# Kernel tuning notes

Measured on AMD Instinct MI355X. Metric: run time of the kernel, lower is better.

The kernel has to match this reference:

```python
"""Hybrid bidirectional encoder block (Griffin/Hawk-style parallel gated merge).

One trunk layer:
  u   = RMSNorm(h)
  z   = u @ W_in            single combined projection, columns partitioned into
                            [B_a | C_a | V_a | Q | K | V | gate_a | gate_b]
  y_a = W_out_a( B_a * dwconv3_centred( C_a * V_a ) )            short gated conv mixer
  y_b = W_o( windowed GQA(rope(Q), rope(K), V), +-128 tokens, per-head sink )
  h   = h + W_mix( sigmoid(gate_a) * y_a + sigmoid(gate_b) * y_b )
  h   = h + W_down( silu(a) * b ),  [a|b] = dwconv3_centred(RMSNorm(h) @ W_up) + bias
Final RMSNorm.

Inputs: x (BATCH, SEQ, D_MODEL) float32 plus per-layer parameters stacked on a
leading DEPTH axis. Output: (BATCH, SEQ, D_MODEL).
"""
import jax, jax.numpy as jnp
from jax import lax
import numpy as np

D_MODEL = 2048
BATCH = 1
SEQ = 16384
DEPTH = 1

D_CONV = D_MODEL // 2
CONV_WIDTH = 3
N_HEADS = 16
N_KV_HEADS = 4
HEAD_DIM = 64
D_ATTN = N_HEADS * HEAD_DIM
D_KV = N_KV_HEADS * HEAD_DIM
WINDOW = 128
BLOCK = 128
ROPE_THETA = 10000.0
N_BRANCH = 2
D_FF = 5632
EPS = 1e-6

SPLIT_SIZES = (D_CONV, D_CONV, D_CONV, D_ATTN, D_KV, D_KV, D_MODEL, D_MODEL)
SPLIT_POINTS = tuple(int(p) for p in np.cumsum(SPLIT_SIZES)[:-1])
D_IN_PROJ = int(sum(SPLIT_SIZES))


def rmsnorm(x, g):
    xf = x.astype(jnp.float32)
    y = xf * lax.rsqrt(jnp.mean(xf * xf, axis=-1, keepdims=True) + EPS)
    return (y * g.astype(jnp.float32)).astype(x.dtype)


def centred_dwconv3(x, w):
    xp = jnp.pad(x, ((0, 0), (1, 1), (0, 0)))
    return xp[:, :-2] * w[0] + xp[:, 1:-1] * w[1] + xp[:, 2:] * w[2]


def rope(x, seq_len):
    half = HEAD_DIM // 2
    inv_freq = ROPE_THETA ** (-jnp.arange(0, half, dtype=jnp.float32) / half)
    ang = jnp.arange(seq_len, dtype=jnp.float32)[:, None] * inv_freq[None, :]
    cos = jnp.cos(ang)[None, :, None, :]
    sin = jnp.sin(ang)[None, :, None, :]
    xf = x.astype(jnp.float32)
    x1, x2 = xf[..., :half], xf[..., half:]
    out = jnp.concatenate([x1 * cos - x2 * sin, x2 * cos + x1 * sin], axis=-1)
    return out.astype(x.dtype)


def banded_window_attention(q, k, v, sink):
    b, s = q.shape[0], q.shape[1]
    nb = s // BLOCK
    grp = N_HEADS // N_KV_HEADS
    qb = q.reshape(b, nb, BLOCK, N_KV_HEADS, grp, HEAD_DIM)
    pad = ((0, 0), (BLOCK, BLOCK), (0, 0), (0, 0))
    kp = jnp.pad(k, pad).reshape(b, nb + 2, BLOCK, N_KV_HEADS, HEAD_DIM)
    vp = jnp.pad(v, pad).reshape(b, nb + 2, BLOCK, N_KV_HEADS, HEAD_DIM)
    kb = jnp.concatenate([kp[:, :-2], kp[:, 1:-1], kp[:, 2:]], axis=2)
    vb = jnp.concatenate([vp[:, :-2], vp[:, 1:-1], vp[:, 2:]], axis=2)
    scale = HEAD_DIM ** -0.5
    scores = jnp.einsum('bnqkgd,bnskd->bnkgqs', qb, kb).astype(jnp.float32) * scale
    blk = jnp.arange(nb)[:, None, None]
    qpos = blk * BLOCK + jnp.arange(BLOCK)[None, :, None]
    kpos = (blk - 1) * BLOCK + jnp.arange(3 * BLOCK)[None, None, :]
    mask = (jnp.abs(kpos - qpos) <= WINDOW) & (kpos >= 0) & (kpos < s)
    scores = jnp.where(mask[None, :, None, None], scores, -jnp.inf)
    sk = sink.astype(jnp.float32).reshape(1, 1, N_KV_HEADS, grp, 1)
    m = jnp.maximum(jnp.max(scores, axis=-1), sk)
    p = jnp.exp(scores - m[..., None])
    denom = jnp.sum(p, axis=-1) + jnp.exp(sk - m)
    p = (p / denom[..., None]).astype(v.dtype)
    out = jnp.einsum('bnkgqs,bnskd->bnqkgd', p, vb)
    return out.reshape(b, s, N_HEADS, HEAD_DIM)


def setup_inputs(seed: int = 0) -> dict:
    key = jax.random.key(seed)
    ks = jax.random.split(key, 16)
    f32 = jnp.float32

    def nrm(k, shape, fan_in):
        return jax.random.normal(k, shape, f32) * (fan_in ** -0.5)

    x = jax.random.normal(ks[0], (BATCH, SEQ, D_MODEL), f32)
    return {
        "x": x,
        "norm_mix_g": 1.0 + 0.02 * jax.random.normal(ks[1], (DEPTH, D_MODEL), f32),
        "w_in": nrm(ks[2], (DEPTH, D_MODEL, D_IN_PROJ), D_MODEL),
        "b_gate": 0.02 * jax.random.normal(ks[3], (DEPTH, N_BRANCH * D_MODEL), f32),
        "conv_a_w": nrm(ks[4], (DEPTH, CONV_WIDTH, D_CONV), CONV_WIDTH),
        "w_out_a": nrm(ks[5], (DEPTH, D_CONV, D_MODEL), D_CONV),
        "sink_logits": 0.5 * jax.random.normal(ks[6], (DEPTH, N_HEADS), f32),
        "w_o_attn": nrm(ks[7], (DEPTH, D_ATTN, D_MODEL), D_ATTN),
        "w_mix_out": nrm(ks[8], (DEPTH, D_MODEL, D_MODEL), D_MODEL),
        "norm_ffn_g": 1.0 + 0.02 * jax.random.normal(ks[9], (DEPTH, D_MODEL), f32),
        "ffn_w_up": nrm(ks[10], (DEPTH, D_MODEL, 2 * D_FF), D_MODEL),
        "ffn_conv_w": nrm(ks[11], (DEPTH, CONV_WIDTH, 2 * D_FF), CONV_WIDTH),
        "ffn_conv_b": 0.02 * jax.random.normal(ks[12], (DEPTH, 2 * D_FF), f32),
        "ffn_w_down": nrm(ks[13], (DEPTH, D_FF, D_MODEL), D_FF),
        "norm_final_g": 1.0 + 0.02 * jax.random.normal(ks[14], (D_MODEL,), f32),
    }


def reference(x, norm_mix_g, w_in, b_gate, conv_a_w, w_out_a, sink_logits, w_o_attn,
              w_mix_out, norm_ffn_g, ffn_w_up, ffn_conv_w, ffn_conv_b, ffn_w_down,
              norm_final_g):
    b, s, _ = x.shape
    h = x
    for l in range(DEPTH):
        u = rmsnorm(h, norm_mix_g[l])
        z = u @ w_in[l]
        b_a, c_a, v_a, q, k, v, gl_a, gl_b = jnp.split(z, SPLIT_POINTS, axis=-1)
        y_a = (b_a * centred_dwconv3(c_a * v_a, conv_a_w[l])) @ w_out_a[l]
        q = rope(q.reshape(b, s, N_HEADS, HEAD_DIM), s)
        k = rope(k.reshape(b, s, N_KV_HEADS, HEAD_DIM), s)
        v = v.reshape(b, s, N_KV_HEADS, HEAD_DIM)
        att = banded_window_attention(q, k, v, sink_logits[l])
        y_b = att.reshape(b, s, D_ATTN) @ w_o_attn[l]
        g_a = jax.nn.sigmoid(gl_a + b_gate[l, :D_MODEL])
        g_b = jax.nn.sigmoid(gl_b + b_gate[l, D_MODEL:])
        h = h + (g_a * y_a + g_b * y_b) @ w_mix_out[l]
        u2 = rmsnorm(h, norm_ffn_g[l])
        up = centred_dwconv3(u2 @ ffn_w_up[l], ffn_conv_w[l]) + ffn_conv_b[l]
        a, gv = up[..., :D_FF], up[..., D_FF:]
        h = h + (jax.nn.silu(a) * gv) @ ffn_w_down[l]
    return rmsnorm(h, norm_final_g)
```

## Files before the change

### kernel.hip

```cpp
#include <hip/hip_runtime.h>
#include <hip/hip_cooperative_groups.h>
#include <cstdio>
#include <cstdint>
namespace cg = cooperative_groups;
#ifndef MK_N_LAUNCHES
#define MK_N_LAUNCHES 1
#endif

namespace pg8 {
#define PG8_LAS __attribute__((address_space(3)))
typedef unsigned short bf16_t;
typedef short bf16x8 __attribute__((ext_vector_type(8)));
typedef float f32x4 __attribute__((ext_vector_type(4)));
typedef unsigned u32x4 __attribute__((ext_vector_type(4)));
constexpr int BM = 256, BK = 64, HALF = 128, HTB = HALF * BK * 2  , STAGE_BYTES = 8 * HTB, NXCD = 8, WGM = 8;

__host__ __device__ __forceinline__ int lds_byte(int r, int c) { const int st = (r >> 4) * 2 + (c >> 5), rr = r & 15, cc = c & 31, ob = rr * 64 + cc * 2; return st * 1024 + (ob ^ (((ob >> 9) & 1) << 5)); }
__host__ __device__ __forceinline__ void stage_rc(int b, int& R, int& C) { const int st = b / 1024, sb = b % 1024, swz = sb ^ (((sb >> 9) & 1) << 5); R = (st >> 1) * 16 + swz / 64; C = (st & 1) * 32 + (swz % 64) / 2; }
__host__ __device__ __forceinline__ int perm32(int rho) { const int n = rho >> 4, i = rho & 15; return 8 * (i >> 2) + 4 * n + (i & 3); }

struct Unit { int pm, pn; };
struct Gemm { const bf16_t* A; const bf16_t* Bt; int M, N, K; };

struct StaticOrder {
    int nM, nN, nwg, G, c;
    __host__ __device__ void init(int M, int N, int G_, int c_) { nM = M / BM; nN = N / BM; nwg = nM * nN; G = G_; c = c_; }
    __host__ __device__ bool next(int i, Unit& u) const {
        const long L = (long)i * G + c; if (L >= nwg) return false;
        int wgid = (int)L; { const int q = nwg / NXCD, r = nwg % NXCD, xcd = wgid % NXCD, off = wgid / NXCD; wgid = (xcd < r ? xcd * (q + 1) : r * (q + 1) + (xcd - r) * q) + off; }
        const int nig = WGM * nN, gid = wgid / nig, fm = gid * WGM, gsz = (nM - fm) < WGM ? (nM - fm) : WGM;
        u.pm = fm + ((wgid % nig) % gsz); u.pn = (wgid % nig) / gsz; return true;
    }
    __device__ __forceinline__ const char* pa(const Gemm& g, const Unit& u, size_t tstep) const { return (const char*)g.A + (size_t)u.pm * tstep; }
    __device__ __forceinline__ const char* pb(const Gemm& g, const Unit& u, size_t tstep) const { return (const char*)g.Bt + (size_t)u.pn * tstep; }
    __device__ __forceinline__ void a_ready(const Unit&) const {}
    __device__ __forceinline__ void done(const Unit&) const {}
};

__device__ __forceinline__ unsigned cvt_pk_bf16(float lo, float hi) { unsigned r; asm volatile("v_cvt_pk_bf16_f32 %0, %1, %2" : "=v"(r) : "v"(lo), "v"(hi)); return r; }
typedef float f32x2 __attribute__((ext_vector_type(2)));
template <class Epi, class Sched, bool ALIGN_EPI = false, bool SP2 = false>
__device__ __forceinline__ void gemm_phase(PG8_LAS unsigned char* lds, const Gemm g, const Sched& S, const Epi& E) {
    const int tid = threadIdx.x, wid = __builtin_amdgcn_readfirstlane(tid >> 6), lane = tid & 63, wr = wid >> 2, wc = wid & 3, fr = lane & 15, fq = lane >> 4;
    const int K = g.K, nt = K / BK;
    unsigned voffA[2], voffB[2];
#pragma unroll
    for (int i = 0; i < 2; ++i) { int R, C; stage_rc(tid * 16 + i * 8192, R, C); const int Rb = Epi::PERM ? ((R & ~31) + perm32(R & 31)) : R;
        voffA[i] = (unsigned)(R * K + C) * 2u; voffB[i] = (unsigned)(Rb * K + C) * 2u; }
    const size_t kstep = (size_t)(BK * 2);
    const size_t hstep = (size_t)HALF * K * 2;
    const size_t tstep = 2 * hstep;
    const unsigned ldsw = (unsigned)wid * 1024u;
    const int aoff = lds_byte(wr * 64 + fr, fq * 8), boff = lds_byte(wc * 32 + fr, fq * 8);
#define PG8_SA(b, h) (((b) * 2 + (h)) * HTB)
#define PG8_SB(b, h) ((4 + (b) * 2 + (h)) * HTB)
#define PG8_STAGE(bufoff, gbase, voff) do { _Pragma("unroll") for (int _i = 0; _i < 2; ++_i) \
        __builtin_amdgcn_global_load_lds((const unsigned*)((const char*)(gbase) + (voff)[_i]), (PG8_LAS unsigned*)(lds + (bufoff) + ldsw + _i * 8192), 16, 0, 0); } while (0)
#define PG8_LDA(dst, b, h) do { _Pragma("unroll") for (int m = 0; m < 4; ++m) _Pragma("unroll") for (int k = 0; k < 2; ++k) dst[m][k] = *(const PG8_LAS bf16x8*)(lds + PG8_SA(b, h) + aoff + m * 2048 + k * 1024); } while (0)
#define PG8_LDB(dst, b, h) do { _Pragma("unroll") for (int n = 0; n < 2; ++n) _Pragma("unroll") for (int k = 0; k < 2; ++k) dst[n][k] = *(const PG8_LAS bf16x8*)(lds + PG8_SB(b, h) + boff + n * 2048 + k * 1024); } while (0)
#define PG8_MMA(ai, bj, At, Bt) do { __builtin_amdgcn_s_setprio(1); _Pragma("unroll") for (int m = 0; m < 4; ++m) _Pragma("unroll") for (int n = 0; n < 2; ++n) _Pragma("unroll") for (int k = 0; k < 2; ++k) \
        acc[ai][bj][m][n] = __builtin_amdgcn_mfma_f32_16x16x32_bf16(Bt[n][k], At[m][k], acc[ai][bj][m][n], 0, 0, 0); __builtin_amdgcn_s_setprio(0); } while (0)
#define PG8_WAIT_V(n) asm volatile("s_waitcnt vmcnt(" #n ")" ::: "memory")
#define PG8_WAIT_L(n) asm volatile("s_waitcnt lgkmcnt(" #n ")" ::: "memory")
#define PG8_BAR __builtin_amdgcn_s_barrier()
#define PG8_SCHED __builtin_amdgcn_sched_barrier(0)
    Unit cur, nxt; int ui = 0;
    if (!S.next(0, cur)) return;
    f32x4 acc[2][2][4][2];
#pragma unroll
    for (int a = 0; a < 2; ++a)
#pragma unroll
        for (int b = 0; b < 2; ++b)
#pragma unroll
            for (int m = 0; m < 4; ++m)
#pragma unroll
                for (int n = 0; n < 2; ++n) acc[a][b][m][n] = (f32x4){0.f, 0.f, 0.f, 0.f};
    bf16x8 At[4][2], B0[2][2], B1[2][2];
    const char* cA = S.pa(g, cur, tstep); const char* cB = S.pb(g, cur, tstep);
    S.a_ready(cur);
    if constexpr (SP2) {
        PG8_STAGE(PG8_SB(0, 0), cB, voffB); PG8_STAGE(PG8_SB(0, 1), cB + hstep, voffB); PG8_STAGE(PG8_SA(0, 0), cA, voffA); PG8_STAGE(PG8_SA(0, 1), cA + hstep, voffA);
        if (wr == 1) PG8_BAR;
        PG8_WAIT_V(2); PG8_BAR;
        PG8_STAGE(PG8_SB(1, 0), cB + kstep, voffB); PG8_STAGE(PG8_SA(1, 0), cA + kstep, voffA); PG8_STAGE(PG8_SB(1, 1), cB + hstep + kstep, voffB);
        PG8_WAIT_V(6); PG8_BAR;
    } else {
        PG8_STAGE(PG8_SB(0, 0), cB, voffB); PG8_STAGE(PG8_SA(0, 0), cA, voffA); PG8_STAGE(PG8_SB(0, 1), cB + hstep, voffB); PG8_STAGE(PG8_SA(0, 1), cA + hstep, voffA);
        if (wr == 1) PG8_BAR;
        PG8_WAIT_V(4); PG8_BAR;
        PG8_STAGE(PG8_SB(1, 0), cB + kstep, voffB); PG8_STAGE(PG8_SA(1, 0), cA + kstep, voffA); PG8_STAGE(PG8_SB(1, 1), cB + hstep + kstep, voffB);
        PG8_WAIT_V(6); PG8_BAR;
    }
    for (;;) {
        const bool has_next = S.next(ui + 1, nxt);
        const char* nA = has_next ? S.pa(g, nxt, tstep) : cA; const char* nB = has_next ? S.pb(g, nxt, tstep) : cB;
        for (int t = 0; t < nt; t += 2) {
            const bool last = (t == nt - 2);
            const char* a1 = cA + (size_t)(t + 1) * kstep;
            const char* a2 = last ? nA : cA + (size_t)(t + 2) * kstep; const char* b2 = last ? nB : cB + (size_t)(t + 2) * kstep;
            const char* a3 = a2 + kstep; const char* b3 = b2 + kstep;
            if (last && has_next) S.a_ready(nxt);
// ... 28 lines not shown
        if constexpr (ALIGN_EPI) { if (wr == 0) PG8_BAR; }
        if constexpr (!Epi::AFTER_DRAIN) { E(acc, cur, wr, wc, fr, fq); S.done(cur); }
        if (!has_next) break;
#pragma unroll
        for (int a = 0; a < 2; ++a)
#pragma unroll
            for (int b = 0; b < 2; ++b)
#pragma unroll
                for (int m = 0; m < 4; ++m)
#pragma unroll
                    for (int n = 0; n < 2; ++n) acc[a][b][m][n] = (f32x4){0.f, 0.f, 0.f, 0.f};
        cur = nxt; cA = nA; cB = nB; ++ui;
        if constexpr (ALIGN_EPI) { if (wr == 1) PG8_BAR; }
    }
    PG8_WAIT_V(0);
    if constexpr (!ALIGN_EPI) { if (wr == 0) PG8_BAR; }
    PG8_BAR;
    if constexpr (Epi::AFTER_DRAIN) { E.fused(acc, cur, wr, wc, fr, fq, lds, wid, lane); S.done(cur); }
#undef PG8_SA
#undef PG8_SB
#undef PG8_STAGE
#undef PG8_LDA
#undef PG8_LDB
#undef PG8_MMA
#undef PG8_WAIT_V
#undef PG8_WAIT_L
#undef PG8_BAR
#undef PG8_SCHED
}
}

using pg8::bf16_t; using pg8::bf16x8; using pg8::f32x4; using pg8::u32x4; using pg8::cvt_pk_bf16; using pg8::Unit; using pg8::Gemm;
#define LAS __attribute__((address_space(3)))
typedef float f32x16 __attribute__((ext_vector_type(16)));
typedef unsigned u32x2 __attribute__((ext_vector_type(2)));
constexpr int SEQ = 16384, DM = 2048, DCONV = 1024, NH = 16, NKV = 4, HD = 64, DATT = 1024, DFF = 5632, FFH = 2816;
constexpr int DIN = 8704;
constexpr int C_BA = 0, C_CA = 1024, C_VA = 2048, C_Q = 3072, C_K = 4096, C_V = 4352, C_GA = 4608, C_GB = 6656;
constexpr float EPS = 1e-6f;
constexpr float LOG2E = 1.4426950408889634f;
constexpr float QSCALE = 0.125f * 1.4426950408889634f;
constexpr int NWAVES = 8, NTHREADS = 512;
constexpr int LDS_BYTES = 147456;

constexpr size_t MiB = (size_t)1 << 20;
constexpr size_t WS_SSQ2 = 0, WS_SSQ3 = 65536, WS_RSTD1 = 131072;
constexpr size_t WS_COS = 1 * MiB, WS_SIN = 3 * MiB;
constexpr size_t WS_WUP = 6 * MiB, WS_WDOWN = 50 * MiB;
constexpr size_t WS_Z = 72 * MiB;
constexpr size_t WS_H1B = 72 * MiB;
constexpr size_t WS_VT = 344 * MiB;
constexpr size_t WS_XB = 352 * MiB, WS_MB = 352 * MiB;
constexpr size_t WS_WIN = 416 * MiB, WS_BT3 = 450 * MiB, WS_WMIX = 458 * MiB;
constexpr size_t WS_UPS = 136 * MiB;
constexpr size_t WS_ACT = 312 * MiB;
constexpr size_t WS_END = 488 * MiB;

__device__ __forceinline__ void unpack8(const u32x4 w, float (&f)[8]) {
    f[0] = __uint_as_float(w.x << 16); f[1] = __uint_as_float(w.x & 0xffff0000u);
    f[2] = __uint_as_float(w.y << 16); f[3] = __uint_as_float(w.y & 0xffff0000u);
    f[4] = __uint_as_float(w.z << 16); f[5] = __uint_as_float(w.z & 0xffff0000u);
    f[6] = __uint_as_float(w.w << 16); f[7] = __uint_as_float(w.w & 0xffff0000u);
}
__device__ __forceinline__ u32x4 pack8(const float (&f)[8]) {
    u32x4 w; w.x = cvt_pk_bf16(f[0], f[1]); w.y = cvt_pk_bf16(f[2], f[3]); w.z = cvt_pk_bf16(f[4], f[5]); w.w = cvt_pk_bf16(f[6], f[7]); return w;
}
__device__ __forceinline__ float sigmoidf_(float v) { return __builtin_amdgcn_rcpf(1.0f + __builtin_amdgcn_exp2f(-v * LOG2E)); }
__device__ __forceinline__ float wave_sum(float v) {
#pragma unroll
    for (int o = 1; o < 64; o <<= 1) v += __shfl_xor(v, o);
    return v;
}

struct Sched1 {
    pg8::StaticOrder so;
    __device__ void init(int G, int c) { so.init(SEQ, DIN, G, c); }
    __device__ bool next(int i, Unit& u) const { return so.next(i, u); }
    __device__ __forceinline__ const char* pa(const Gemm& g, const Unit& u, size_t tstep) const { return u.pn == 17 ? (const char*)g.Bt + (size_t)17 * tstep : (const char*)g.A + (size_t)u.pm * tstep; }
    __device__ __forceinline__ const char* pb(const Gemm& g, const Unit& u, size_t tstep) const { return u.pn == 17 ? (const char*)g.A + (size_t)u.pm * tstep : (const char*)g.Bt + (size_t)u.pn * tstep; }
    __device__ __forceinline__ void a_ready(const Unit&) const {}
    __device__ __forceinline__ void done(const Unit&) const {}
};
struct Sched3 {
    pg8::StaticOrder so;
    __device__ void init(int G, int c) { so.init(SEQ, DM, G, c); }
    __device__ bool next(int i, Unit& u) const { if (!so.next(i >> 1, u)) return false; if (i & 1) { u.pm += 64; u.pn += 8; } return true; }
    __device__ __forceinline__ const char* pa(const Gemm& g, const Unit& u, size_t tstep) const { return (const char*)g.A + (size_t)u.pm * tstep; }
    __device__ __forceinline__ const char* pb(const Gemm& g, const Unit& u, size_t tstep) const { return (const char*)g.Bt + (size_t)u.pn * tstep; }
    __device__ __forceinline__ void a_ready(const Unit&) const {}
    __device__ __forceinline__ void done(const Unit&) const {}
};

struct Epi1 {
    static constexpr bool PERM = true, AFTER_DRAIN = false;
    bf16_t* z; bf16_t* vT; const float* rstd1; const float* cosT; const float* sinT; const float* bgate;
    __device__ __forceinline__ void operator()(const f32x4 (&acc)[2][2][4][2], const Unit& u, int wr, int wc, int fr, int fq) const {
        if (u.pn == 17) {
#pragma unroll
            for (int bj = 0; bj < 2; ++bj) {
                const int tok0 = u.pm * 256 + bj * 128 + wc * 32 + 8 * fq;
                const f32x4 r0 = *(const f32x4*)(rstd1 + tok0), r1 = *(const f32x4*)(rstd1 + tok0 + 4);
#pragma unroll
                for (int ai = 0; ai < 2; ++ai)
#pragma unroll
                    for (int m = 0; m < 4; ++m) {
                        const int d = ai * 128 + wr * 64 + m * 16 + fr;
                        const f32x4 v0 = acc[ai][bj][m][0] * r0, v1 = acc[ai][bj][m][1] * r1;
                        u32x4 w; w.x = cvt_pk_bf16(v0[0], v0[1]); w.y = cvt_pk_bf16(v0[2], v0[3]); w.z = cvt_pk_bf16(v1[0], v1[1]); w.w = cvt_pk_bf16(v1[2], v1[3]);
                        *(u32x4*)(vT + (size_t)d * SEQ + tok0) = w;
                    }
            }
            return;
        }
        const int kind = u.pn < 12 ? 0 : (u.pn < 17 ? 1 : 2);
#pragma unroll
        for (int ai = 0; ai < 2; ++ai)
#pragma unroll
            for (int m = 0; m < 4; ++m) {
                const int row = u.pm * 256 + ai * 128 + wr * 64 + m * 16 + fr;
                const float rs = rstd1[row];
                bf16_t* zr = z + (size_t)row * DIN;
#pragma unroll
                for (int bj = 0; bj < 2; ++bj) {
                    const int col0 = u.pn * 256 + bj * 128 + wc * 32 + 8 * fq;
                    f32x4 v0 = acc[ai][bj][m][0] * rs, v1 = acc[ai][bj][m][1] * rs;
                    if (kind == 1) {
                        const int hb = col0 & ~63, G4 = ((col0 & 63) >> 3) * 4;
                        const f32x4 cs = *(const f32x4*)(cosT + (size_t)row * 32 + G4), sn = *(const f32x4*)(sinT + (size_t)row * 32 + G4);
                        f32x4 o0 = v0 * cs - v1 * sn, o1 = v1 * cs + v0 * sn;
                        if (u.pn < 16) { o0 = o0 * QSCALE; o1 = o1 * QSCALE; }
                        u32x2 w0, w1; w0.x = cvt_pk_bf16(o0[0], o0[1]); w0.y = cvt_pk_bf16(o0[2], o0[3]); w1.x = cvt_pk_bf16(o1[0], o1[1]); w1.y = cvt_pk_bf16(o1[2], o1[3]);
                        *(u32x2*)(zr + hb + G4) = w0; *(u32x2*)(zr + hb + 32 + G4) = w1;
                    } else {
                        if (kind == 2) {
                            const f32x4 b0 = *(const f32x4*)(bgate + (col0 - C_GA)), b1 = *(const f32x4*)(bgate + (col0 - C_GA) + 4);
                            v0 = v0 + b0; v1 = v1 + b1;
#pragma unroll
                            for (int j = 0; j < 4; ++j) { v0[j] = sigmoidf_(v0[j]); v1[j] = sigmoidf_(v1[j]); }
                        }
                        u32x4 w; w.x = cvt_pk_bf16(v0[0], v0[1]); w.y = cvt_pk_bf16(v0[2], v0[3]); w.z = cvt_pk_bf16(v1[0], v1[1]); w.w = cvt_pk_bf16(v1[2], v1[3]);
                        *(u32x4*)(zr + col0) = w;
                    }
                }
            }
    }
};
struct Epi3 {
    static constexpr bool PERM = true, AFTER_DRAIN = false;
    const bf16_t* z; bf16_t* P; bf16_t* mb;
    __device__ __forceinline__ void operator()(const f32x4 (&acc)[2][2][4][2], const Unit& u, int wr, int wc, int fr, int fq) const {
        const bool second = u.pm >= 64; const int pm = u.pm & 63, pn = u.pn & 7;
#pragma unroll
        for (int ai = 0; ai < 2; ++ai)
#pragma unroll
            for (int m = 0; m < 4; ++m) {
                const int row = pm * 256 + ai * 128 + wr * 64 + m * 16 + fr;
#pragma unroll
                for (int bj = 0; bj < 2; ++bj) {
                    const int col0 = pn * 256 + bj * 128 + wc * 32 + 8 * fq;
                    float g[8]; unpack8(*(const u32x4*)(z + (size_t)row * DIN + (second ? C_GB : C_GA) + col0), g);
                    float v[8];
#pragma unroll
                    for (int j = 0; j < 4; ++j) { v[j] = acc[ai][bj][m][0][j] * g[j]; v[4 + j] = acc[ai][bj][m][1][j] * g[4 + j]; }
                    if (second) {
                        float p[8]; unpack8(*(const u32x4*)(P + (size_t)row * DM + col0), p);
#pragma unroll
                        for (int j = 0; j < 8; ++j) v[j] += p[j];
                        *(u32x4*)(mb + (size_t)row * DM + col0) = pack8(v);
                    } else {
                        *(u32x4*)(P + (size_t)row * DM + col0) = pack8(v);
                    }
                }
            }
    }
};
struct EpiRes {
    static constexpr bool PERM = true, AFTER_DRAIN = false;
    const float* hin; float* hout; bf16_t* hb; float* ssq;
    __device__ __forceinline__ void operator()(const f32x4 (&acc)[2][2][4][2], const Unit& u, int wr, int wc, int fr, int fq) const {
#pragma unroll
        for (int ai = 0; ai < 2; ++ai)
#pragma unroll
            for (int m = 0; m < 4; ++m) {
                const int row = u.pm * 256 + ai * 128 + wr * 64 + m * 16 + fr;
                float ss = 0.f;
#pragma unroll
                for (int bj = 0; bj < 2; ++bj) {
                    const int col0 = u.pn * 256 + bj * 128 + wc * 32 + 8 * fq;
                    const size_t off = (size_t)row * DM + col0;
                    const f32x4 h0 = *(const f32x4*)(hin + off) + acc[ai][bj][m][0], h1 = *(const f32x4*)(hin + off + 4) + acc[ai][bj][m][1];
                    *(f32x4*)(hout + off) = h0; *(f32x4*)(hout + off + 4) = h1;
                    ss += (h0[0] * h0[0] + h0[1] * h0[1]) + (h0[2] * h0[2] + h0[3] * h0[3]) + (h1[0] * h1[0] + h1[1] * h1[1]) + (h1[2] * h1[2] + h1[3] * h1[3]);
                    if (hb) { u32x4 w; w.x = cvt_pk_bf16(h0[0], h0[1]); w.y = cvt_pk_bf16(h0[2], h0[3]); w.z = cvt_pk_bf16(h1[0], h1[1]); w.w = cvt_pk_bf16(h1[2], h1[3]); *(u32x4*)(hb + off) = w; }
                }
                ss += __shfl_xor(ss, 16); ss += __shfl_xor(ss, 32);
                if (fq == 0) unsafeAtomicAdd(ssq + row, ss);
            }
    }
};
struct Epi5 {
    static constexpr bool PERM = true, AFTER_DRAIN = false;
    bf16_t* ups; const float* ssq2;
    __device__ __forceinline__ void operator()(const f32x4 (&acc)[2][2][4][2], const Unit& u, int wr, int wc, int fr, int fq) const {
#pragma unroll
        for (int ai = 0; ai < 2; ++ai)
#pragma unroll
            for (int m = 0; m < 4; ++m) {
                const int row = u.pm * 256 + ai * 128 + wr * 64 + m * 16 + fr;
                const float rs = 1.0f / sqrtf(ssq2[row] * (1.0f / DM) + EPS);
#pragma unroll
                for (int bj = 0; bj < 2; ++bj) {
                    const int col0 = u.pn * 256 + bj * 128 + wc * 32 + 8 * fq;
                    const f32x4 v0 = acc[ai][bj][m][0] * rs, v1 = acc[ai][bj][m][1] * rs;
                    u32x4 w; w.x = cvt_pk_bf16(v0[0], v0[1]); w.y = cvt_pk_bf16(v0[2], v0[3]); w.z = cvt_pk_bf16(v1[0], v1[1]); w.w = cvt_pk_bf16(v1[2], v1[3]);
                    *(u32x4*)(ups + (size_t)row * (2 * FFH) + col0) = w;
                }
            }
    }
};

enum { RM_ID = 0, RM_WIN = 1, RM_UP = 2 };
template <int RM> __device__ __forceinline__ int rowmap(int n) {
    if (RM == RM_WIN) { if (n >= C_Q && n < C_V) { const int base = n & ~63, d = n & 63; return base + 8 * ((d & 31) >> 2) + 4 * (d >> 5) + (d & 3); } return n; }
    if (RM == RM_UP) { const int isgv = n >= DFF ? 1 : 0; const int cc = n - DFF * isgv; const int half = cc >= FFH ? 1 : 0; const int j = cc - FFH * half; return 2 * FFH * half + FFH * isgv + j; }
    return n;
}
template <int RM> __device__ __forceinline__ void p0_transpose_item(const float* W, const float* gk, int K, int N, bf16_t* WT, int row_off, LAS float* scr, int item, int lane) {
    const int nblk = N / 64, kb = item / nblk, nb = item - kb * nblk, k0 = 64 * kb, n0 = 64 * nb;
    const int r = lane >> 4, n4 = (lane & 15) * 4;
    f32x4 v[16];
#pragma unroll
    for (int i = 0; i < 16; ++i) v[i] = *(const f32x4*)(W + (size_t)(k0 + 4 * i + r) * N + n0 + n4);
#pragma unroll
    for (int i = 0; i < 16; ++i) {
        const int kk = 4 * i + r; f32x4 w = v[i]; if (gk) w = w * gk[k0 + kk];
        LAS float* d = scr + kk * 65 + n4; d[0] = w[0]; d[1] = w[1]; d[2] = w[2]; d[3] = w[3];
    }
    asm volatile("s_waitcnt lgkmcnt(0)" ::: "memory");
    const int c = lane & 7;
#pragma unroll
    for (int j = 0; j < 8; ++j) { const int n = (lane >> 3) + 8 * j; const LAS float* s = scr + (8 * c) * 65 + n;
        u32x4 o; o.x = cvt_pk_bf16(s[0 * 65], s[1 * 65]); o.y = cvt_pk_bf16(s[2 * 65], s[3 * 65]); o.z = cvt_pk_bf16(s[4 * 65], s[5 * 65]); o.w = cvt_pk_bf16(s[6 * 65], s[7 * 65]);
        *(u32x4*)(WT + (size_t)(row_off + rowmap<RM>(n0 + n)) * K + k0 + 8 * c) = o; }
    asm volatile("s_waitcnt lgkmcnt(0)" ::: "memory");
}

struct Args { const float* in[15]; float* out; unsigned char* ws; int ph_lo, ph_hi; };

__device__ __forceinline__ void phase_prologue(const Args& a, LAS unsigned char* lds, int tid, int lane, int wave, int vcu, int G) {
    unsigned char* ws = a.ws;
    LAS float* scr = (LAS float*)(lds + wave * 16640);
    const int gw = vcu * NWAVES + wave, NGW = G * NWAVES;
    constexpr int I_IN = (DM / 64) * (DIN / 64), I_OA = (DCONV / 64) * (DM / 64), I_OB = (DATT / 64) * (DM / 64), I_MIX = (DM / 64) * (DM / 64), I_UP = (DM / 64) * (2 * DFF / 64), I_DN = (DFF / 64) * (DM / 64);
    constexpr int NITEMS = I_IN + I_OA + I_OB + I_MIX + I_UP + I_DN;
    for (int it = gw; it < NITEMS; it += NGW) {
        int r = it;
        if (r < I_IN) { p0_transpose_item<RM_WIN>(a.in[2], a.in[1], DM, DIN, (bf16_t*)(ws + WS_WIN), 0, scr, r, lane); continue; } r -= I_IN;
        if (r < I_OA) { p0_transpose_item<RM_ID>(a.in[5], nullptr, DCONV, DM, (bf16_t*)(ws + WS_BT3), 0, scr, r, lane); continue; } r -= I_OA;
        if (r < I_OB) { p0_transpose_item<RM_ID>(a.in[7], nullptr, DATT, DM, (bf16_t*)(ws + WS_BT3), DM, scr, r, lane); continue; } r -= I_OB;
        if (r < I_MIX) { p0_transpose_item<RM_ID>(a.in[8], nullptr, DM, DM, (bf16_t*)(ws + WS_WMIX), 0, scr, r, lane); continue; } r -= I_MIX;
        if (r < I_UP) { p0_transpose_item<RM_UP>(a.in[10], a.in[9], DM, 2 * DFF, (bf16_t*)(ws + WS_WUP), 0, scr, r, lane); continue; } r -= I_UP;
        p0_transpose_item<RM_ID>(a.in[13], nullptr, DFF, DM, (bf16_t*)(ws + WS_WDOWN), 0, scr, r, lane);
    }
    const float* x = a.in[0]; bf16_t* xb = (bf16_t*)(ws + WS_XB); float* rstd1 = (float*)(ws + WS_RSTD1);
    for (int m = gw; m < SEQ; m += NGW) {
        const f32x4* xr = (const f32x4*)(x + (size_t)m * DM) + lane; f32x4 v[8]; float s = 0.f;
#pragma unroll
        for (int j = 0; j < 8; ++j) { v[j] = xr[64 * j]; s += (v[j][0] * v[j][0] + v[j][1] * v[j][1]) + (v[j][2] * v[j][2] + v[j][3] * v[j][3]); }
        s = wave_sum(s);
        u32x2* o8 = (u32x2*)(xb + (size_t)m * DM) + lane;
#pragma unroll
        for (int j = 0; j < 8; ++j) { u32x2 w; w.x = cvt_pk_bf16(v[j][0], v[j][1]); w.y = cvt_pk_bf16(v[j][2], v[j][3]); o8[64 * j] = w; }
        if (lane == 0) rstd1[m] = 1.0f / sqrtf(s * (1.0f / DM) + EPS);
    }
    const int gt = vcu * NTHREADS + tid, NGT = G * NTHREADS;
    float* cosT = (float*)(ws + WS_COS); float* sinT = (float*)(ws + WS_SIN);
    for (int idx = gt; idx < SEQ * 32; idx += NGT) {
// ... 76 lines not shown
        const LAS unsigned char* kp = lds + (32 * (sb + tl) + pi) * KROW + 16 * hi;
        f32x16 acc = (f32x16){0.f, 0.f, 0.f, 0.f, 0.f, 0.f, 0.f, 0.f, 0.f, 0.f, 0.f, 0.f, 0.f, 0.f, 0.f, 0.f};
#pragma unroll
        for (int ds = 0; ds < 4; ++ds) { const bf16x8 kf = *(const LAS bf16x8*)(kp + 32 * ds); acc = __builtin_amdgcn_mfma_f32_32x32x16_bf16(kf, qr[ds], acc, 0, 0, 0); }
        s[tl] = acc;
    }
    const float sinkl = sink[head] * LOG2E;
    float mx = sinkl;
    const int qpos = q0w + l31;
#pragma unroll
    for (int tl = 0; tl < 9; ++tl)
#pragma unroll
        for (int r = 0; r < 16; ++r) {
            const int kpos = q0w - 128 + 32 * tl + 16 * (r >> 3) + 8 * hi + (r & 7);
            const int dlt = kpos - qpos;
            const bool ok = (dlt >= -128) && (dlt <= 128) && (kpos >= 0) && (kpos < SEQ);
            const float v = ok ? s[tl][r] : -INFINITY;
            s[tl][r] = v; mx = fmaxf(mx, v);
        }
    mx = fmaxf(mx, __shfl_xor(mx, 32));
    float sum = 0.f;
#pragma unroll
    for (int tl = 0; tl < 9; ++tl)
#pragma unroll
        for (int r = 0; r < 16; ++r) { const float p = __builtin_amdgcn_exp2f(s[tl][r] - mx); s[tl][r] = p; sum += p; }
    sum += __shfl_xor(sum, 32);
    const float inv = 1.0f / (sum + __builtin_amdgcn_exp2f(sinkl - mx));
    f32x16 o[2];
    o[0] = (f32x16){0.f, 0.f, 0.f, 0.f, 0.f, 0.f, 0.f, 0.f, 0.f, 0.f, 0.f, 0.f, 0.f, 0.f, 0.f, 0.f}; o[1] = o[0];
#pragma unroll
    for (int tl = 0; tl < 9; ++tl)
#pragma unroll
        for (int s2 = 0; s2 < 2; ++s2) {
            u32x4 pw; pw.x = cvt_pk_bf16(s[tl][8 * s2 + 0], s[tl][8 * s2 + 1]); pw.y = cvt_pk_bf16(s[tl][8 * s2 + 2], s[tl][8 * s2 + 3]);
            pw.z = cvt_pk_bf16(s[tl][8 * s2 + 4], s[tl][8 * s2 + 5]); pw.w = cvt_pk_bf16(s[tl][8 * s2 + 6], s[tl][8 * s2 + 7]);
            const bf16x8 pb = __builtin_bit_cast(bf16x8, pw);
#pragma unroll
            for (int db = 0; db < 2; ++db) {
                const bf16x8 vf = *(const LAS bf16x8*)(lds + LDS_KB + (32 * db + l31) * VROW + (32 * (sb + tl) + 16 * s2 + 8 * hi) * 2);
                o[db] = __builtin_amdgcn_mfma_f32_32x32x16_bf16(vf, pb, o[db], 0, 0, 0);
            }
        }
    bf16_t* orow = att + (size_t)(q0w + l31) * DATT + head * 64;
#pragma unroll
    for (int db = 0; db < 2; ++db)
#pragma unroll
        for (int rg = 0; rg < 4; ++rg) {
            u32x2 w; w.x = cvt_pk_bf16(o[db][4 * rg + 0] * inv, o[db][4 * rg + 1] * inv); w.y = cvt_pk_bf16(o[db][4 * rg + 2] * inv, o[db][4 * rg + 3] * inv);
            *(u32x2*)(orow + 32 * db + 8 * rg + 4 * hi) = w;
        }
    __syncthreads();
}

__device__ __forceinline__ void load_up(const bf16_t* ups, int t, int j0, float (&ua)[8], float (&ug)[8]) {
    if (t < 0 || t >= SEQ) {
#pragma unroll
        for (int j = 0; j < 8; ++j) { ua[j] = 0.f; ug[j] = 0.f; }
        return;
    }
    unpack8(*(const u32x4*)(ups + (size_t)t * (2 * FFH) + j0), ua); unpack8(*(const u32x4*)(ups + (size_t)t * (2 * FFH) + FFH + j0), ug);
}
__device__ __forceinline__ void phase_ffnconv(const Args& a, int half, int lane, int gw, int NGW) {
    const bf16_t* ups = (const bf16_t*)(a.ws + WS_UPS); bf16_t* act = (bf16_t*)(a.ws + WS_ACT); const float* cw = a.in[11]; const float* cb = a.in[12];
    for (int it = gw; it < (SEQ / 16) * 6; it += NGW) {
        const int run = it / 6, cg6 = it - run * 6, chunk = 64 * cg6 + lane, t0 = run * 16;
        if (chunk >= FFH / 8) continue;
        const int j0 = 8 * chunk, ca = FFH * half + j0;
        float wa0[8], wa1[8], wa2[8], ba[8], wg0[8], wg1[8], wg2[8], bg[8];
#pragma unroll
        for (int j = 0; j < 8; ++j) {
            wa0[j] = cw[ca + j]; wa1[j] = cw[2 * DFF + ca + j]; wa2[j] = cw[4 * DFF + ca + j]; ba[j] = cb[ca + j];
            wg0[j] = cw[DFF + ca + j]; wg1[j] = cw[3 * DFF + ca + j]; wg2[j] = cw[5 * DFF + ca + j]; bg[j] = cb[DFF + ca + j];
        }
        float pa_[8], pg_[8], ca_[8], cg_[8], na_[8], ng_[8];
        load_up(ups, t0 - 1, j0, pa_, pg_); load_up(ups, t0, j0, ca_, cg_);
        for (int t = t0; t < t0 + 16; ++t) {
            load_up(ups, t + 1, j0, na_, ng_);
            float o[8];
#pragma unroll
            for (int j = 0; j < 8; ++j) {
                const float A = wa0[j] * pa_[j] + wa1[j] * ca_[j] + wa2[j] * na_[j] + ba[j];
                const float Gv = wg0[j] * pg_[j] + wg1[j] * cg_[j] + wg2[j] * ng_[j] + bg[j];
                o[j] = A * sigmoidf_(A) * Gv;
                pa_[j] = ca_[j]; ca_[j] = na_[j]; pg_[j] = cg_[j]; cg_[j] = ng_[j];
            }
            *(u32x4*)(act + (size_t)t * DFF + ca) = pack8(o);
        }
    }
}

constexpr size_t WS_BAR = 196608 + 256;
__device__ __forceinline__ void grid_barrier(unsigned* cnt, unsigned target) {
    asm volatile("s_waitcnt vmcnt(0)" ::: "memory");
    __syncthreads();
    if (threadIdx.x == 0) {
        __builtin_amdgcn_fence(__ATOMIC_RELEASE, "agent");
        asm volatile("s_waitcnt vmcnt(0)" ::: "memory");
        __hip_atomic_fetch_add(cnt, 1u, __ATOMIC_RELAXED, __HIP_MEMORY_SCOPE_AGENT);
        while (__hip_atomic_load(cnt, __ATOMIC_RELAXED, __HIP_MEMORY_SCOPE_AGENT) < target) __builtin_amdgcn_s_sleep(2);
        __builtin_amdgcn_fence(__ATOMIC_ACQUIRE, "agent");
        asm volatile("s_waitcnt vmcnt(0)" ::: "memory");
    }
    __syncthreads();
}

__global__ void __launch_bounds__(NTHREADS, 2) fwd_megakernel(Args args) {
    extern __shared__ __attribute__((aligned(16))) unsigned char lds_raw[];
    LAS unsigned char* lds = (LAS unsigned char*)lds_raw;
    const int tid = threadIdx.x, lane = tid & 63, wave = __builtin_amdgcn_readfirstlane(tid >> 6);
    const int G = gridDim.x, bx = blockIdx.x;
    const int vcu = (G % 8 == 0) ? (bx % 8) * (G / 8) + bx / 8 : bx;
    const int gw = vcu * NWAVES + wave, NGW = G * NWAVES;
    unsigned char* ws = args.ws;
    const int lo = args.ph_lo, hi = args.ph_hi;
#define IN(k) (lo <= (k) && (k) < hi)
    unsigned* barw = (unsigned*)(ws + WS_BAR); unsigned nbar = 0;
#define SEAM(k) do { if (IN(k) && IN((k) + 1)) { nbar += (unsigned)G; grid_barrier(barw, nbar); } } while (0)

    if (IN(0)) {
        if (bx == 0 && tid == 0) __hip_atomic_store(barw, 0u, __ATOMIC_RELAXED, __HIP_MEMORY_SCOPE_AGENT);
        phase_prologue(args, lds, tid, lane, wave, vcu, G);
#ifdef PROBE_DUP_P0
        __syncthreads(); phase_prologue(args, lds, tid, lane, wave, vcu, G);
#endif
    }
    if (IN(0) && IN(1)) { cg::this_grid().sync(); }
    if (IN(1)) {
        Gemm g{(const bf16_t*)(ws + WS_XB), (const bf16_t*)(ws + WS_WIN), SEQ, DIN, DM}; Sched1 S; S.init(G, bx);
        Epi1 E{(bf16_t*)(ws + WS_Z), (bf16_t*)(ws + WS_VT), (const float*)(ws + WS_RSTD1), (const float*)(ws + WS_COS), (const float*)(ws + WS_SIN), args.in[3]};
        pg8::gemm_phase<Epi1, Sched1, true, true>(lds, g, S, E);
    }
    SEAM(1);
    if (IN(2)) {
        phase_mixer(args, lane, gw, NGW);
        const bf16_t* z = (const bf16_t*)(ws + WS_Z); const bf16_t* vT = (const bf16_t*)(ws + WS_VT); bf16_t* att = (bf16_t*)args.out + (size_t)SEQ * DCONV;
        for (int u = vcu; u < NKV * (SEQ / 64); u += G) attn_unit(lds, z, vT, att, args.in[6], u & 3, u >> 2, tid);
#ifdef PROBE_DUP_ATT
        for (int u = vcu; u < NKV * (SEQ / 64); u += G) attn_unit(lds, z, vT, att, args.in[6], u & 3, u >> 2, tid);
#endif
#ifdef PROBE_DUP_MIX
        phase_mixer(args, lane, gw, NGW);
#endif
    }
    SEAM(2);
    if (IN(3)) {
        Gemm g{(const bf16_t*)args.out, (const bf16_t*)(ws + WS_BT3), 2 * SEQ, 2 * DM, DCONV}; Sched3 S; S.init(G, bx);
        Epi3 E{(const bf16_t*)(ws + WS_Z), (bf16_t*)args.out + (size_t)2 * SEQ * DCONV, (bf16_t*)(ws + WS_MB)};
        pg8::gemm_phase<Epi3, Sched3, true, true>(lds, g, S, E);
    }
    SEAM(3);
    if (IN(4)) {
        Gemm g{(const bf16_t*)(ws + WS_MB), (const bf16_t*)(ws + WS_WMIX), SEQ, DM, DM}; pg8::StaticOrder S; S.init(SEQ, DM, G, bx);
        EpiRes E{args.in[0], args.out, (bf16_t*)(ws + WS_H1B), (float*)(ws + WS_SSQ2)};
        pg8::gemm_phase<EpiRes, pg8::StaticOrder, true, true>(lds, g, S, E);
    }
    SEAM(4);
#pragma unroll 1
    for (int half = 0; half < 2; ++half) {
        if (IN(5 + 2 * half)) {
            Gemm g{(const bf16_t*)(ws + WS_H1B), (const bf16_t*)(ws + WS_WUP) + (size_t)half * (2 * FFH) * DM, SEQ, 2 * FFH, DM}; pg8::StaticOrder S; S.init(SEQ, 2 * FFH, G, bx);
            Epi5 E{(bf16_t*)(ws + WS_UPS), (const float*)(ws + WS_SSQ2)};
            pg8::gemm_phase<Epi5, pg8::StaticOrder, true, true>(lds, g, S, E);
#ifdef PROBE_DUP_G5
            if (half == 0) { __syncthreads(); pg8::gemm_phase<Epi5, pg8::StaticOrder, true, true>(lds, g, S, E); }
#endif
        }
        SEAM(5 + 2 * half);
        if (IN(6 + 2 * half)) { phase_ffnconv(args, half, lane, gw, NGW);
#ifdef PROBE_DUP_CONV
            if (half == 0) phase_ffnconv(args, half, lane, gw, NGW);
#endif
        }
        SEAM(6 + 2 * half);
    }
    if (IN(9)) {
        Gemm g{(const bf16_t*)(ws + WS_ACT), (const bf16_t*)(ws + WS_WDOWN), SEQ, DM, DFF}; pg8::StaticOrder S; S.init(SEQ, DM, G, bx);
        EpiRes E{args.out, args.out, nullptr, (float*)(ws + WS_SSQ3)};
        pg8::gemm_phase<EpiRes, pg8::StaticOrder, true, true>(lds, g, S, E);
    }
    SEAM(9);
#ifdef PROBE_BARS
    for (int rep = 0; rep < 10; ++rep) { nbar += (unsigned)G; grid_barrier(barw, nbar); }
#endif
    if (IN(10)) {
        const float* ssq3 = (const float*)(ws + WS_SSQ3); const float* gf = args.in[14];
        for (int m = gw; m < SEQ; m += NGW) {
            const float rs = 1.0f / sqrtf(ssq3[m] * (1.0f / DM) + EPS);
            f32x4* xr = (f32x4*)(args.out + (size_t)m * DM) + lane; const f32x4* gr = (const f32x4*)gf + lane;
#pragma unroll
            for (int j = 0; j < 8; ++j) { const f32x4 v = xr[64 * j] * rs * gr[64 * j]; xr[64 * j] = v; }
        }
    }
#undef IN
#undef SEAM
}

constexpr int N_PHASES = 11;
extern "C" void kernel_launch(void* const* d_in, const int* in_sizes, int n_in, void* d_out, int out_size, void* d_ws, size_t ws_size, hipStream_t stream) {
    static int grid = 0;
    if (grid == 0) {
        if (n_in != 15 || in_sizes[0] != SEQ * DM || out_size != SEQ * DM || ws_size < WS_END) { fprintf(stderr, "kernel_launch: unexpected shapes / workspace (n_in %d, in0 %d, out %d, ws %zu)\n", n_in, n_in > 0 ? in_sizes[0] : -1, out_size, ws_size); grid = -1; return; }
        int dev = 0, cus = 0;
        if (hipGetDevice(&dev) != hipSuccess || hipDeviceGetAttribute(&cus, hipDeviceAttributeMultiprocessorCount, dev) != hipSuccess) { grid = -1; return; }
        if (hipFuncSetAttribute((const void*)fwd_megakernel, hipFuncAttributeMaxDynamicSharedMemorySize, LDS_BYTES) != hipSuccess) { fprintf(stderr, "kernel_launch: hipFuncSetAttribute failed\n"); grid = -1; return; }
        int per_cu = 0;
        if (hipOccupancyMaxActiveBlocksPerMultiprocessor(&per_cu, (const void*)fwd_megakernel, NTHREADS, LDS_BYTES) != hipSuccess || per_cu < 1) { fprintf(stderr, "kernel_launch: occupancy query says %d blocks per CU\n", per_cu); (void)hipGetLastError(); }
        grid = cus;
    }
    if (grid < 0) return;
    Args a{};
    for (int i = 0; i < 15; ++i) a.in[i] = (const float*)d_in[i];
    a.out = (float*)d_out; a.ws = (unsigned char*)d_ws;
#if MK_N_LAUNCHES == 1
    a.ph_lo = 0; a.ph_hi = N_PHASES;
    void* kargs[] = {&a};
    hipError_t e = hipLaunchCooperativeKernel((const void*)fwd_megakernel, dim3(grid), dim3(NTHREADS), kargs, LDS_BYTES, stream);
    if (e != hipSuccess) fprintf(stderr, "kernel_launch: cooperative launch failed: %s (grid %d)\n", hipGetErrorString(e), grid);
#else
    for (int ph = 0; ph < N_PHASES; ++ph) {
        a.ph_lo = ph; a.ph_hi = ph + 1;
        hipLaunchKernelGGL(fwd_megakernel, dim3(grid), dim3(NTHREADS), LDS_BYTES, stream, a);
    }
#endif
}
```

Measured before the change: 2.398 ms.

## Fuse FFN depthwise conv and SiLU gating into the up-projection GEMM epilogue

The two-half FFN up-projection GEMMs, each followed by a separate conv pass over a bf16 intermediate, become one GEMM. Its epilogue applies the RMSNorm scale, the 3-tap depthwise conv, the bias and silu gating directly in registers. This relies on A-row permutation (PERMA) and an interleaved W_up row map so each lane holds consecutive tokens and a/gate columns sit together. Only slab-boundary rows need neighbours from other tiles; these are written to an edge buffer and patched in a small fixup phase. This removes the full ups write/read round trip and two grid barriers, at the cost of a heavier epilogue and an extra fixup pass.

Measured after the change: 2.164 ms. 1.11x faster.

```diff
diff --git a/kernel.hip b/kernel.hip
--- a/kernel.hip
+++ b/kernel.hip
@@ -46,7 +46,8 @@
     unsigned voffA[2], voffB[2];
 #pragma unroll
     for (int i = 0; i < 2; ++i) { int R, C; stage_rc(tid * 16 + i * 8192, R, C); const int Rb = Epi::PERM ? ((R & ~31) + perm32(R & 31)) : R;
-        voffA[i] = (unsigned)(R * K + C) * 2u; voffB[i] = (unsigned)(Rb * K + C) * 2u; }
+        const int Ra = Epi::PERMA ? ((R & ~63) + 4 * (R & 15) + ((R >> 4) & 3)) : R;
+        voffA[i] = (unsigned)(Ra * K + C) * 2u; voffB[i] = (unsigned)(Rb * K + C) * 2u; }
     const size_t kstep = (size_t)(BK * 2);
     const size_t hstep = (size_t)HALF * K * 2;
     const size_t tstep = 2 * hstep;
@@ -181,7 +182,7 @@
 constexpr size_t WS_VT = 344 * MiB;
 constexpr size_t WS_XB = 352 * MiB, WS_MB = 352 * MiB;
 constexpr size_t WS_WIN = 416 * MiB, WS_BT3 = 450 * MiB, WS_WMIX = 458 * MiB;
-constexpr size_t WS_UPS = 136 * MiB;
+constexpr size_t WS_EDGE = 136 * MiB;
 constexpr size_t WS_ACT = 312 * MiB;
 constexpr size_t WS_END = 488 * MiB;
 
@@ -221,7 +222,7 @@
 };
 
 struct Epi1 {
-    static constexpr bool PERM = true, AFTER_DRAIN = false;
+    static constexpr bool PERM = true, PERMA = false, AFTER_DRAIN = false;
     bf16_t* z; bf16_t* vT; const float* rstd1; const float* cosT; const float* sinT; const float* bgate;
     __device__ __forceinline__ void operator()(const f32x4 (&acc)[2][2][4][2], const Unit& u, int wr, int wc, int fr, int fq) const {
         if (u.pn == 17) {
@@ -275,7 +276,7 @@
     }
 };
 struct Epi3 {
-    static constexpr bool PERM = true, AFTER_DRAIN = false;
+    static constexpr bool PERM = true, PERMA = false, AFTER_DRAIN = false;
     const bf16_t* z; bf16_t* P; bf16_t* mb;
     __device__ __forceinline__ void operator()(const f32x4 (&acc)[2][2][4][2], const Unit& u, int wr, int wc, int fr, int fq) const {
         const bool second = u.pm >= 64; const int pm = u.pm & 63, pn = u.pn & 7;
@@ -304,7 +305,7 @@
     }
 };
 struct EpiRes {
-    static constexpr bool PERM = true, AFTER_DRAIN = false;
+    static constexpr bool PERM = true, PERMA = false, AFTER_DRAIN = false;
     const float* hin; float* hout; bf16_t* hb; float* ssq;
     __device__ __forceinline__ void operator()(const f32x4 (&acc)[2][2][4][2], const Unit& u, int wr, int wc, int fr, int fq) const {
 #pragma unroll
@@ -327,31 +328,73 @@
             }
     }
 };
-struct Epi5 {
-    static constexpr bool PERM = true, AFTER_DRAIN = false;
-    bf16_t* ups; const float* ssq2;
+struct Epi5F {
+    static constexpr bool PERM = true, PERMA = true, AFTER_DRAIN = false;
+    bf16_t* act; bf16_t* edge; const float* ssq2; const float* cw; const float* cb;
     __device__ __forceinline__ void operator()(const f32x4 (&acc)[2][2][4][2], const Unit& u, int wr, int wc, int fr, int fq) const {
-#pragma unroll
-        for (int ai = 0; ai < 2; ++ai)
+        const int ch0 = u.pn * 128 + wc * 32 + 8 * fq;
+#pragma unroll
+        for (int ai = 0; ai < 2; ++ai) {
+            const int rbase = u.pm * 256 + ai * 128 + wr * 64, slab = rbase >> 6;
+            const f32x4 sq = *(const f32x4*)(ssq2 + rbase + 4 * fr);
+            float rs[4];
+#pragma unroll
+            for (int m = 0; m < 4; ++m) rs[m] = 1.0f / sqrtf(sq[m] * (1.0f / DM) + EPS);
+            f32x4 V[2][4][2];
+#pragma unroll
+            for (int bj = 0; bj < 2; ++bj)
+#pragma unroll
+                for (int m = 0; m < 4; ++m)
+#pragma unroll
+                    for (int n = 0; n < 2; ++n) V[bj][m][n] = acc[ai][bj][m][n] * rs[m];
+            if (fr == 0 || fr == 15) {
+                const int e0 = fr == 0 ? 0 : 2;
+#pragma unroll
+                for (int e = 0; e < 2; ++e)
+#pragma unroll
+                    for (int bj = 0; bj < 2; ++bj) {
+                        const f32x4 v0 = fr == 0 ? V[bj][e][0] : V[bj][2 + e][0], v1 = fr == 0 ? V[bj][e][1] : V[bj][2 + e][1];
+                        u32x4 w; w.x = cvt_pk_bf16(v0[0], v0[1]); w.y = cvt_pk_bf16(v0[2], v0[3]); w.z = cvt_pk_bf16(v1[0], v1[1]); w.w = cvt_pk_bf16(v1[2], v1[3]);
+                        *(u32x4*)(edge + ((size_t)((slab * 4 + e0 + e) * 2 + bj)) * DFF + ch0) = w;
+                    }
+            }
+            u32x2 PK[4][2];
+#pragma unroll
+            for (int n = 0; n < 2; ++n) {
+                f32x4 O[2][4];
+#pragma unroll
+                for (int bj = 0; bj < 2; ++bj) {
+                    f32x4 pv, nx;
+#pragma unroll
+                    for (int j = 0; j < 4; ++j) { pv[j] = __shfl_up(V[bj][3][n][j], 1, 16); nx[j] = __shfl_down(V[bj][0][n][j], 1, 16); }
+                    const int pc = bj * DFF + ch0 + 4 * n;
+                    const f32x4 w0 = *(const f32x4*)(cw + pc), w1 = *(const f32x4*)(cw + 2 * DFF + pc), w2 = *(const f32x4*)(cw + 4 * DFF + pc), bb = *(const f32x4*)(cb + pc);
+                    O[bj][0] = w0 * pv + w1 * V[bj][0][n] + w2 * V[bj][1][n] + bb;
+                    O[bj][1] = w0 * V[bj][0][n] + w1 * V[bj][1][n] + w2 * V[bj][2][n] + bb;
+                    O[bj][2] = w0 * V[bj][1][n] + w1 * V[bj][2][n] + w2 * V[bj][3][n] + bb;
+                    O[bj][3] = w0 * V[bj][2][n] + w1 * V[bj][3][n] + w2 * nx + bb;
+                }
+#pragma unroll
+                for (int m = 0; m < 4; ++m) {
+                    float r[4];
+#pragma unroll
+                    for (int j = 0; j < 4; ++j) { const float A = O[0][m][j]; r[j] = A * sigmoidf_(A) * O[1][m][j]; }
+                    PK[m][n].x = cvt_pk_bf16(r[0], r[1]); PK[m][n].y = cvt_pk_bf16(r[2], r[3]);
+                }
+            }
 #pragma unroll
             for (int m = 0; m < 4; ++m) {
-                const int row = u.pm * 256 + ai * 128 + wr * 64 + m * 16 + fr;
-                const float rs = 1.0f / sqrtf(ssq2[row] * (1.0f / DM) + EPS);
-#pragma unroll
-                for (int bj = 0; bj < 2; ++bj) {
-                    const int col0 = u.pn * 256 + bj * 128 + wc * 32 + 8 * fq;
-                    const f32x4 v0 = acc[ai][bj][m][0] * rs, v1 = acc[ai][bj][m][1] * rs;
-                    u32x4 w; w.x = cvt_pk_bf16(v0[0], v0[1]); w.y = cvt_pk_bf16(v0[2], v0[3]); w.z = cvt_pk_bf16(v1[0], v1[1]); w.w = cvt_pk_bf16(v1[2], v1[3]);
-                    *(u32x4*)(ups + (size_t)row * (2 * FFH) + col0) = w;
-                }
-            }
+                u32x4 w; w.x = PK[m][0].x; w.y = PK[m][0].y; w.z = PK[m][1].x; w.w = PK[m][1].y;
+                *(u32x4*)(act + (size_t)(rbase + 4 * fr + m) * DFF + ch0) = w;
+            }
+        }
     }
 };
 
 enum { RM_ID = 0, RM_WIN = 1, RM_UP = 2 };
 template <int RM> __device__ __forceinline__ int rowmap(int n) {
     if (RM == RM_WIN) { if (n >= C_Q && n < C_V) { const int base = n & ~63, d = n & 63; return base + 8 * ((d & 31) >> 2) + 4 * (d >> 5) + (d & 3); } return n; }
-    if (RM == RM_UP) { const int isgv = n >= DFF ? 1 : 0; const int cc = n - DFF * isgv; const int half = cc >= FFH ? 1 : 0; const int j = cc - FFH * half; return 2 * FFH * half + FFH * isgv + j; }
+    if (RM == RM_UP) { const int isgv = n >= DFF ? 1 : 0; const int cc = n - DFF * isgv; return 256 * (cc >> 7) + 128 * isgv + (cc & 127); }
     return n;
 }
 template <int RM> __device__ __forceinline__ void p0_transpose_item(const float* W, const float* gk, int K, int N, bf16_t* WT, int row_off, LAS float* scr, int item, int lane) {
@@ -534,40 +577,33 @@
     __syncthreads();
 }
 
-__device__ __forceinline__ void load_up(const bf16_t* ups, int t, int j0, float (&ua)[8], float (&ug)[8]) {
-    if (t < 0 || t >= SEQ) {
-#pragma unroll
-        for (int j = 0; j < 8; ++j) { ua[j] = 0.f; ug[j] = 0.f; }
+__device__ __forceinline__ void load_edge(const bf16_t* edge, int slab, int e, int bj, int ch, float (&f)[8]) {
+    if (slab < 0 || slab >= SEQ / 64) {
+#pragma unroll
+        for (int j = 0; j < 8; ++j) f[j] = 0.f;
         return;
     }
-    unpack8(*(const u32x4*)(ups + (size_t)t * (2 * FFH) + j0), ua); unpack8(*(const u32x4*)(ups + (size_t)t * (2 * FFH) + FFH + j0), ug);
-}
-__device__ __forceinline__ void phase_ffnconv(const Args& a, int half, int lane, int gw, int NGW) {
-    const bf16_t* ups = (const bf16_t*)(a.ws + WS_UPS); bf16_t* act = (bf16_t*)(a.ws + WS_ACT); const float* cw = a.in[11]; const float* cb = a.in[12];
-    for (int it = gw; it < (SEQ / 16) * 6; it += NGW) {
-        const int run = it / 6, cg6 = it - run * 6, chunk = 64 * cg6 + lane, t0 = run * 16;
-        if (chunk >= FFH / 8) continue;
-        const int j0 = 8 * chunk, ca = FFH * half + j0;
-        float wa0[8], wa1[8], wa2[8], ba[8], wg0[8], wg1[8], wg2[8], bg[8];
-#pragma unroll
-        for (int j = 0; j < 8; ++j) {
-            wa0[j] = cw[ca + j]; wa1[j] = cw[2 * DFF + ca + j]; wa2[j] = cw[4 * DFF + ca + j]; ba[j] = cb[ca + j];
-            wg0[j] = cw[DFF + ca + j]; wg1[j] = cw[3 * DFF + ca + j]; wg2[j] = cw[5 * DFF + ca + j]; bg[j] = cb[DFF + ca + j];
-        }
-        float pa_[8], pg_[8], ca_[8], cg_[8], na_[8], ng_[8];
-        load_up(ups, t0 - 1, j0, pa_, pg_); load_up(ups, t0, j0, ca_, cg_);
-        for (int t = t0; t < t0 + 16; ++t) {
-            load_up(ups, t + 1, j0, na_, ng_);
-            float o[8];
-#pragma unroll
-            for (int j = 0; j < 8; ++j) {
-                const float A = wa0[j] * pa_[j] + wa1[j] * ca_[j] + wa2[j] * na_[j] + ba[j];
-                const float Gv = wg0[j] * pg_[j] + wg1[j] * cg_[j] + wg2[j] * ng_[j] + bg[j];
-                o[j] = A * sigmoidf_(A) * Gv;
-                pa_[j] = ca_[j]; ca_[j] = na_[j]; pg_[j] = cg_[j]; cg_[j] = ng_[j];
-            }
-            *(u32x4*)(act + (size_t)t * DFF + ca) = pack8(o);
-        }
+    unpack8(*(const u32x4*)(edge + ((size_t)((slab * 4 + e) * 2 + bj)) * DFF + ch), f);
+}
+__device__ __forceinline__ void phase_fixup(const Args& a, int gt, int NGT) {
+    const bf16_t* edge = (const bf16_t*)(a.ws + WS_EDGE); bf16_t* act = (bf16_t*)(a.ws + WS_ACT); const float* cw = a.in[11]; const float* cb = a.in[12];
+    for (int idx = gt; idx < (SEQ / 64) * 2 * (DFF / 8); idx += NGT) {
+        const int rowi = idx / (DFF / 8), chunk = idx - rowi * (DFF / 8), slab = rowi >> 1, last = rowi & 1, ch = 8 * chunk;
+        const int row = 64 * slab + (last ? 63 : 0);
+        float o[2][8];
+#pragma unroll
+        for (int bj = 0; bj < 2; ++bj) {
+            float p[8], c[8], n[8];
+            if (last) { load_edge(edge, slab, 2, bj, ch, p); load_edge(edge, slab, 3, bj, ch, c); load_edge(edge, slab + 1, 0, bj, ch, n); }
+            else      { load_edge(edge, slab - 1, 3, bj, ch, p); load_edge(edge, slab, 0, bj, ch, c); load_edge(edge, slab, 1, bj, ch, n); }
+            const int pc = bj * DFF + ch;
+#pragma unroll
+            for (int j = 0; j < 8; ++j) o[bj][j] = cw[pc + j] * p[j] + cw[2 * DFF + pc + j] * c[j] + cw[4 * DFF + pc + j] * n[j] + cb[pc + j];
+        }
+        float r[8];
+#pragma unroll
+        for (int j = 0; j < 8; ++j) r[j] = o[0][j] * sigmoidf_(o[0][j]) * o[1][j];
+        *(u32x4*)(act + (size_t)row * DFF + ch) = pack8(r);
     }
 }
 
@@ -637,34 +673,24 @@
         pg8::gemm_phase<EpiRes, pg8::StaticOrder, true, true>(lds, g, S, E);
     }
     SEAM(4);
-#pragma unroll 1
-    for (int half = 0; half < 2; ++half) {
-        if (IN(5 + 2 * half)) {
-            Gemm g{(const bf16_t*)(ws + WS_H1B), (const bf16_t*)(ws + WS_WUP) + (size_t)half * (2 * FFH) * DM, SEQ, 2 * FFH, DM}; pg8::StaticOrder S; S.init(SEQ, 2 * FFH, G, bx);
-            Epi5 E{(bf16_t*)(ws + WS_UPS), (const float*)(ws + WS_SSQ2)};
-            pg8::gemm_phase<Epi5, pg8::StaticOrder, true, true>(lds, g, S, E);
-#ifdef PROBE_DUP_G5
-            if (half == 0) { __syncthreads(); pg8::gemm_phase<Epi5, pg8::StaticOrder, true, true>(lds, g, S, E); }
-#endif
-        }
-        SEAM(5 + 2 * half);
-        if (IN(6 + 2 * half)) { phase_ffnconv(args, half, lane, gw, NGW);
-#ifdef PROBE_DUP_CONV
-            if (half == 0) phase_ffnconv(args, half, lane, gw, NGW);
-#endif
-        }
-        SEAM(6 + 2 * half);
-    }
-    if (IN(9)) {
+    if (IN(5)) {
+        Gemm g{(const bf16_t*)(ws + WS_H1B), (const bf16_t*)(ws + WS_WUP), SEQ, 2 * DFF, DM}; pg8::StaticOrder S; S.init(SEQ, 2 * DFF, G, bx);
+        Epi5F E{(bf16_t*)(ws + WS_ACT), (bf16_t*)(ws + WS_EDGE), (const float*)(ws + WS_SSQ2), args.in[11], args.in[12]};
+        pg8::gemm_phase<Epi5F, pg8::StaticOrder, true, true>(lds, g, S, E);
+    }
+    SEAM(5);
+    if (IN(6)) { phase_fixup(args, vcu * NTHREADS + tid, G * NTHREADS); }
+    SEAM(6);
+    if (IN(7)) {
         Gemm g{(const bf16_t*)(ws + WS_ACT), (const bf16_t*)(ws + WS_WDOWN), SEQ, DM, DFF}; pg8::StaticOrder S; S.init(SEQ, DM, G, bx);
         EpiRes E{args.out, args.out, nullptr, (float*)(ws + WS_SSQ3)};
         pg8::gemm_phase<EpiRes, pg8::StaticOrder, true, true>(lds, g, S, E);
     }
-    SEAM(9);
+    SEAM(7);
 #ifdef PROBE_BARS
     for (int rep = 0; rep < 10; ++rep) { nbar += (unsigned)G; grid_barrier(barw, nbar); }
 #endif
-    if (IN(10)) {
+    if (IN(8)) {
         const float* ssq3 = (const float*)(ws + WS_SSQ3); const float* gf = args.in[14];
         for (int m = gw; m < SEQ; m += NGW) {
             const float rs = 1.0f / sqrtf(ssq3[m] * (1.0f / DM) + EPS);
@@ -677,7 +703,7 @@
 #undef SEAM
 }
 
-constexpr int N_PHASES = 11;
+constexpr int N_PHASES = 9;
 extern "C" void kernel_launch(void* const* d_in, const int* in_sizes, int n_in, void* d_out, int out_size, void* d_ws, size_t ws_size, hipStream_t stream) {
     static int grid = 0;
     if (grid == 0) {
```
